# Kernel tuning notes

Measured on AMD Instinct MI355X. Metric: run time of the kernel, lower is better.

The kernel has to match this reference:

```python
import math
import jax, jax.numpy as jnp
from jax import lax
import numpy as np

D_MODEL = 1024
BATCH = 8
SEQ = 4096
DEPTH = 2

F32 = jnp.float32
EPS = 1e-6
NEG_INF = -1e30
ROPE_THETA = 10000.0
BLOCK = 128
HEAD_DIM = 64

SWA_HEADS = 8
SWA_KV_HEADS = 2
SWA_WINDOW = 128
S5_CHANNELS = 512
S5_GROUP = 16
S5_GROUPS = S5_CHANNELS // S5_GROUP
S5_STATE = 64
S5_DT_MIN = 1e-3
S5_DT_MAX = 1e-1
RET_HEADS = 4
RET_QK_DIM = 64
RET_V_DIM = 128
RET_CHUNK = 128
MLA_HEADS = 8
MLA_Q_RANK = 256
MLA_KV_RANK = 128
MLA_NOPE_DIM = 64
MLA_ROPE_DIM = 32
MLA_V_DIM = 64
N_BRANCH = 4
BRANCH_WIDTH = 512
D_FF = 4 * D_MODEL

SWA_Q_W = SWA_HEADS * HEAD_DIM
SWA_KV_W = SWA_KV_HEADS * HEAD_DIM
RET_QK_W = RET_HEADS * RET_QK_DIM
RET_V_W = RET_HEADS * RET_V_DIM
IN_SPLITS = (SWA_Q_W, SWA_KV_W, SWA_KV_W,
             S5_CHANNELS,
             RET_QK_W, RET_QK_W, RET_V_W, RET_V_W,
             MLA_Q_RANK, MLA_KV_RANK, MLA_ROPE_DIM,
             N_BRANCH * D_MODEL)
D_IN = sum(IN_SPLITS)


def rms_norm(x, g):
    xf = x.astype(F32)
    y = xf * lax.rsqrt(jnp.mean(xf * xf, axis=-1, keepdims=True) + EPS)
    return (y * g.astype(F32)).astype(x.dtype)


def rope_tables(seq, dim):
    inv = 1.0 / (ROPE_THETA ** (jnp.arange(0, dim, 2, dtype=F32) / dim))
    ang = jnp.arange(seq, dtype=F32)[:, None] * inv[None, :]
    return jnp.cos(ang), jnp.sin(ang)


def apply_rope(x, cos, sin):
    xf = x.astype(F32)
    x1, x2 = jnp.split(xf, 2, axis=-1)
    c = cos[None, :, None, :]
    s = sin[None, :, None, :]
    return jnp.concatenate([x1 * c - x2 * s, x2 * c + x1 * s], axis=-1).astype(x.dtype)


def swa_attention(q, k, v, sinks):
    b, s_len, h, d = q.shape
    nb = s_len // BLOCK
    grp = h // SWA_KV_HEADS
    qb = q.reshape(b, nb, BLOCK, SWA_KV_HEADS, grp, d)

    def with_prev(t):
        tb = t.reshape(b, nb, BLOCK, SWA_KV_HEADS, d)
        prev = jnp.pad(tb[:, :-1], ((0, 0), (1, 0), (0, 0), (0, 0), (0, 0)))
        return jnp.concatenate([prev, tb], axis=2)

    kb, vb = with_prev(k), with_prev(v)
    sc = jnp.einsum('bnqkgd,bnckd->bnkgqc', qb, kb, preferred_element_type=F32) * (d ** -0.5)
    qi = jnp.arange(BLOCK)[:, None] + BLOCK
    kj = jnp.arange(2 * BLOCK)[None, :]
    diff = qi - kj
    band = (diff >= 0) & (diff < SWA_WINDOW)
    has_prev = (jnp.arange(nb) > 0)[:, None, None] | (kj >= BLOCK)[None]
    mask = (band[None] & has_prev)[None, :, None, None]
    sc = jnp.where(mask, sc, NEG_INF)
    sink = sinks.astype(F32).reshape(1, 1, SWA_KV_HEADS, grp, 1, 1)
    m = jnp.maximum(jnp.max(sc, axis=-1, keepdims=True), sink)
    p = jnp.exp(sc - m)
    denom = jnp.sum(p, axis=-1, keepdims=True) + jnp.exp(sink - m)
    o = jnp.einsum('bnkgqc,bnckd->bnqkgd', (p / denom).astype(v.dtype), vb)
    return o.reshape(b, s_len, h * d)


def s5_ssm(u, lam_re, lam_im, log_dt, b_re, b_im, c_re, c_im, d_skip, w_glu):
    b, s_len, _ = u.shape
    uf = u.astype(F32).reshape(b, s_len, S5_GROUPS, S5_GROUP)
    dt = jnp.exp(log_dt.astype(F32))[:, None]
    lr, li = lam_re.astype(F32), lam_im.astype(F32)
    mag = jnp.exp(lr * dt)
    ab_re, ab_im = mag * jnp.cos(li * dt), mag * jnp.sin(li * dt)
    den = lr * lr + li * li
    nr, ni = ab_re - 1.0, ab_im
    f_re = (nr * lr + ni * li) / den
    f_im = (ni * lr - nr * li) / den
    br, bi = b_re.astype(F32), b_im.astype(F32)
    bb_re = f_re[..., None] * br - f_im[..., None] * bi
    bb_im = f_re[..., None] * bi + f_im[..., None] * br
    bu_re = jnp.einsum('bsgc,gpc->bsgp', uf, bb_re)
    bu_im = jnp.einsum('bsgc,gpc->bsgp', uf, bb_im)
    a_re = jnp.broadcast_to(ab_re, bu_re.shape)
    a_im = jnp.broadcast_to(ab_im, bu_im.shape)

    def combine(left, right):
        a1r, a1i, b1r, b1i = left
        a2r, a2i, b2r, b2i = right
        return (a1r * a2r - a1i * a2i, a1r * a2i + a1i * a2r,
                a2r * b1r - a2i * b1i + b2r, a2r * b1i + a2i * b1r + b2i)

    _, _, x_re, x_im = lax.associative_scan(combine, (a_re, a_im, bu_re, bu_im), axis=1)
    y = (jnp.einsum('bsgp,gcp->bsgc', x_re, c_re.astype(F32))
         - jnp.einsum('bsgp,gcp->bsgc', x_im, c_im.astype(F32)))
    y = y.reshape(b, s_len, S5_CHANNELS) + d_skip.astype(F32) * u.astype(F32)
    z = jax.nn.gelu(y).astype(u.dtype)
    za, zb = jnp.split(z @ w_glu, 2, axis=-1)
    return za * jax.nn.sigmoid(zb)


def retention(q, k, v, g, cos, sin):
    b, s_len, h, dk = q.shape
    dv = v.shape[-1]
    c = RET_CHUNK
    nc = s_len // c
    qf = apply_rope(q, cos, sin).astype(F32)
    kf = apply_rope(k, cos, sin).astype(F32) * (dk ** -0.5)
    qc = qf.reshape(b, nc, c, h, dk)
    kc = kf.reshape(b, nc, c, h, dk)
    vc = v.astype(F32).reshape(b, nc, c, h, dv)
    log_gamma = jnp.log1p(-jnp.exp2(-5.0 - jnp.arange(h, dtype=F32)))
    idx = jnp.arange(c, dtype=F32)
    diff = idx[:, None] - idx[None, :]
    decay = jnp.where(diff >= 0, jnp.exp(log_gamma[:, None, None] * jnp.maximum(diff, 0.0)), 0.0)
    inner_s = jnp.einsum('bnqhd,bnkhd->bnhqk', qc, kc) * decay
    inner = jnp.einsum('bnhqk,bnkhe->bnqhe', inner_s, vc)
    k_w = jnp.exp(log_gamma[None, :] * (c - 1 - idx)[:, None])
    upd = jnp.einsum('bnkhd,bnkhe->bnhde', kc * k_w[None, None, :, :, None], vc)
    chunk_decay = jnp.exp(log_gamma * c)[None, :, None, None]

    def step(state, u_n):
        return state * chunk_decay + u_n, state

    _, prev = lax.scan(step, jnp.zeros((b, h, dk, dv), F32), jnp.moveaxis(upd, 1, 0))
    prev = jnp.moveaxis(prev, 0, 1)
    q_w = jnp.exp(log_gamma[None, :] * (idx + 1.0)[:, None])
    cross = jnp.einsum('bnqhd,bnhde->bnqhe', qc * q_w[None, None, :, :, None], prev)
    y = (inner + cross).reshape(b, s_len, h, dv)
    mu = jnp.mean(y, axis=-1, keepdims=True)
    var = jnp.mean(jnp.square(y - mu), axis=-1, keepdims=True)
    y = ((y - mu) * lax.rsqrt(var + EPS)).reshape(b, s_len, h * dv)
    return (jax.nn.silu(g.astype(F32)) * y).astype(v.dtype)


def mla_attention(c_q, c_kv, k_rope, g_q, g_kv, w_uq, w_ukv, cos, sin):
    b, s_len, _ = c_q.shape
    h = MLA_HEADS
    q = (rms_norm(c_q, g_q) @ w_uq).reshape(b, s_len, h, MLA_NOPE_DIM + MLA_ROPE_DIM)
    q_nope = q[..., :MLA_NOPE_DIM]
    q_rope = apply_rope(q[..., MLA_NOPE_DIM:], cos, sin)
    kv = (rms_norm(c_kv, g_kv) @ w_ukv).reshape(b, s_len, h, MLA_NOPE_DIM + MLA_V_DIM)
    k_nope, v = kv[..., :MLA_NOPE_DIM], kv[..., MLA_NOPE_DIM:]
    k_r = apply_rope(k_rope[:, :, None, :], cos, sin)[:, :, 0]
    scale = (MLA_NOPE_DIM + MLA_ROPE_DIM) ** -0.5
    nb = s_len // BLOCK
    qn_b = jnp.moveaxis(q_nope.reshape(b, nb, BLOCK, h, MLA_NOPE_DIM), 1, 0)
    qr_b = jnp.moveaxis(q_rope.reshape(b, nb, BLOCK, h, MLA_ROPE_DIM), 1, 0)
    kpos = jnp.arange(s_len)

    def one_block(args):
        qn, qr, i = args
        sc = (jnp.einsum('bqhd,bkhd->bhqk', qn, k_nope, preferred_element_type=F32)
              + jnp.einsum('bqhd,bkd->bhqk', qr, k_r, preferred_element_type=F32)) * scale
        qpos = i * BLOCK + jnp.arange(BLOCK)
        sc = jnp.where(kpos[None, :] <= qpos[:, None], sc, NEG_INF)
        p = jax.nn.softmax(sc, axis=-1).astype(v.dtype)
        return jnp.einsum('bhqk,bkhe->bqhe', p, v)

    o = lax.map(one_block, (qn_b, qr_b, jnp.arange(nb)))
    return jnp.moveaxis(o, 0, 1).reshape(b, s_len, h * MLA_V_DIM)


def setup_inputs(seed: int = 0) -> dict:
    key = jax.random.key(seed)
    ks = jax.random.split(key, 32)
    L = DEPTH

    def nrm(k, shape, scale):
        return jax.random.normal(k, shape, F32) * scale

    def gain(k, shape):
        return 1.0 + 0.05 * jax.random.normal(k, shape, F32)

    n_idx = jnp.arange(S5_STATE, dtype=F32)
    return {
        "x": jax.random.normal(ks[0], (BATCH, SEQ, D_MODEL), F32),
        "g_pre_mix": gain(ks[1], (L, D_MODEL)),
        "g_post_mix": gain(ks[2], (L, D_MODEL)),
        "g_pre_mlp": gain(ks[3], (L, D_MODEL)),
        "g_post_mlp": gain(ks[4], (L, D_MODEL)),
        "w_in": nrm(ks[5], (L, D_MODEL, D_IN), D_MODEL ** -0.5),
        "swa_sinks": nrm(ks[6], (L, SWA_HEADS), 0.5),
        "s5_lam_re": -0.5 + 0.01 * jax.random.normal(ks[7], (L, S5_GROUPS, S5_STATE), F32),
        "s5_lam_im": math.pi * n_idx + 0.01 * jax.random.normal(ks[8], (L, S5_GROUPS, S5_STATE), F32),
        "s5_log_dt": jax.random.uniform(ks[9], (L, S5_GROUPS), F32, math.log(S5_DT_MIN), math.log(S5_DT_MAX)),
        "s5_b_re": nrm(ks[10], (L, S5_GROUPS, S5_STATE, S5_GROUP), (2 * S5_GROUP) ** -0.5),
        "s5_b_im": nrm(ks[11], (L, S5_GROUPS, S5_STATE, S5_GROUP), (2 * S5_GROUP) ** -0.5),
        "s5_c_re": nrm(ks[12], (L, S5_GROUPS, S5_GROUP, S5_STATE), (2 * S5_STATE) ** -0.5),
        "s5_c_im": nrm(ks[13], (L, S5_GROUPS, S5_GROUP, S5_STATE), (2 * S5_STATE) ** -0.5),
        "s5_d": nrm(ks[14], (L, S5_CHANNELS), 1.0),
        "s5_w_glu": nrm(ks[15], (L, S5_CHANNELS, 2 * S5_CHANNELS), S5_CHANNELS ** -0.5),
        "mla_g_q": gain(ks[16], (L, MLA_Q_RANK)),
        "mla_g_kv": gain(ks[17], (L, MLA_KV_RANK)),
        "mla_w_uq": nrm(ks[18], (L, MLA_Q_RANK, MLA_HEADS * (MLA_NOPE_DIM + MLA_ROPE_DIM)), MLA_Q_RANK ** -0.5),
        "mla_w_ukv": nrm(ks[19], (L, MLA_KV_RANK, MLA_HEADS * (MLA_NOPE_DIM + MLA_V_DIM)), MLA_KV_RANK ** -0.5),
        "w_branch": nrm(ks[20], (L, N_BRANCH, BRANCH_WIDTH, D_MODEL), BRANCH_WIDTH ** -0.5),
        "w_out": nrm(ks[21], (L, D_MODEL, D_MODEL), D_MODEL ** -0.5),
        "w_ff1": nrm(ks[22], (L, D_MODEL, D_FF), D_MODEL ** -0.5),
        "w_ff2": nrm(ks[23], (L, D_FF, D_MODEL), D_FF ** -0.5),
    }


def reference(x, g_pre_mix, g_post_mix, g_pre_mlp, g_post_mlp, w_in, swa_sinks,
              s5_lam_re, s5_lam_im, s5_log_dt, s5_b_re, s5_b_im, s5_c_re, s5_c_im,
              s5_d, s5_w_glu, mla_g_q, mla_g_kv, mla_w_uq, mla_w_ukv,
              w_branch, w_out, w_ff1, w_ff2):
    b, s_len, _ = x.shape
    cos_h, sin_h = rope_tables(s_len, HEAD_DIM)
    cos_r, sin_r = rope_tables(s_len, MLA_ROPE_DIM)
    split_at = tuple(int(i) for i in np.cumsum(IN_SPLITS)[:-1])
# ... rest of the reference not shown
```

## Files before the change

kernel.hip:

```cpp
#include <hip/hip_runtime.h>
#include <hip/hip_cooperative_groups.h>
#include <cstdio>
#include <cstdint>
namespace cg = cooperative_groups;

#ifndef N_LAUNCH_MODE
#define N_LAUNCH_MODE 1
#endif

#ifndef PROBE_SKIP
#define PROBE_SKIP 0
#endif
#ifndef PROBE_PRE
#define PROBE_PRE 0
#endif

#define LAS __attribute__((address_space(3)))
#define DI __device__ __forceinline__
typedef unsigned short bf16_t;
typedef short bf16x8 __attribute__((ext_vector_type(8)));
typedef float f32x4 __attribute__((ext_vector_type(4)));
typedef float f32x16 __attribute__((ext_vector_type(16)));
typedef unsigned u32x4 __attribute__((ext_vector_type(4)));
typedef unsigned u32x2 __attribute__((ext_vector_type(2)));
// ... 196 lines not shown
        EPI_LOOP_BEGIN
            const int pos = row & (SEQ - 1);
            const bool r64 = (col0 < C_SV) || (col0 >= C_RQ && col0 < C_RV);
            const bool r32 = (col0 >= C_KR && col0 < C_KR + 32);
            if (r64) rope8(v0, v1, ropeH + pos * 32 + ((col0 & 63) >> 1));
            if (r32) rope8(v0, v1, ropeR + pos * 16 + ((col0 - C_KR) >> 1));
            float sc = 1.f;
            if (col0 < C_SK) sc = 0.125f * LOG2E;
            if (col0 >= C_RK && col0 < C_RV) sc = 0.125f;
            v0 = v0 * sc; v1 = v1 * sc;
            if (col0 >= C_CQ && col0 < C_KR) {
                float s = (v0[0] * v0[0] + v0[1] * v0[1]) + (v0[2] * v0[2] + v0[3] * v0[3]) + (v1[0] * v1[0] + v1[1] * v1[1]) + (v1[2] * v1[2] + v1[3] * v1[3]);
                s += __shfl_xor(s, 16); s += __shfl_xor(s, 32);
                if (fq == 0) { if (col0 < C_CKV) ssq_q[row * 8 + bj * 4 + wc] = s; else ssq_kv[row * 4 + wc] = s; }
            }
            if (col0 >= C_U && col0 < C_RQ) { const int ch = col0 - C_U; const int R = (ch >> 4) * 1024 + (row >> 5);
                *(u32x4*)(P + (size_t)R * PP + C_U + (row & 31) * 16 + (ch & 15)) = pack8(v0, v1); }
            else *(u32x4*)(P + (size_t)row * PP + col0) = pack8(v0, v1);
        EPI_LOOP_END
    }
};
struct EpiLE {
    bf16_t* LEb;
    DI void operator()(const AccT& acc, const Unit& u, int wr, int wc, int fr, int fq) const {
        asm volatile("" : "+v"(fr), "+v"(fq));
        EPI_LOOP_BEGIN
            if (bj == 0) *(u32x4*)(LEb + (size_t)row * 128 + (col0 & 127)) = pack8(v0, v1);
        EPI_LOOP_END
    }
};
DI float gelu_tanh(float y) { const float t = 0.7978845608028654f * (y + 0.044715f * y * y * y); const float e = ex2(2.f * LOG2E * t); const float th = 1.f - 2.f * __builtin_amdgcn_rcpf(e + 1.f); return 0.5f * y * (1.f + th); }
struct EpiS5Out {
    bf16_t* P; const float* dskip;
    DI void operator()(const AccT& acc, const Unit& u, int wr, int wc, int fr, int fq) const {
        asm volatile("" : "+v"(fr), "+v"(fq));
        EPI_LOOP_BEGIN
            const int g = row >> 10, cr = row & 1023, t = (col0 & 511) >> 4, c0 = col0 & 15;
            const size_t token = (size_t)(cr >> 7) * SEQ + (size_t)(cr & 127) * 32 + t;
            const u32x4 uv = *(const u32x4*)(P + (size_t)row * PP + C_U + t * 16 + c0);
            const f32x4 d0 = *(const f32x4*)(dskip + 16 * g + c0), d1 = *(const f32x4*)(dskip + 16 * g + c0 + 4);
            v0[0] = gelu_tanh(v0[0] + d0[0] * bflo(uv.x)); v0[1] = gelu_tanh(v0[1] + d0[1] * bfhi(uv.x)); v0[2] = gelu_tanh(v0[2] + d0[2] * bflo(uv.y)); v0[3] = gelu_tanh(v0[3] + d0[3] * bfhi(uv.y));
            v1[0] = gelu_tanh(v1[0] + d1[0] * bflo(uv.z)); v1[1] = gelu_tanh(v1[1] + d1[1] * bfhi(uv.z)); v1[2] = gelu_tanh(v1[2] + d1[2] * bflo(uv.w)); v1[3] = gelu_tanh(v1[3] + d1[3] * bfhi(uv.w));
            const int ch = 16 * g + c0;
            *(u32x4*)(P + token * PP + (ch < 256 ? C_SK + ch : C_CQ + ch - 256)) = pack8(v0, v1);
        EPI_LOOP_END
    }
};
struct EpiQup {
    bf16_t* Qm; const float2* ropeR; const float* ssq_q;
    DI void operator()(const AccT& acc, const Unit& u, int wr, int wc, int fr, int fq) const {
        asm volatile("" : "+v"(fr), "+v"(fq));
        EPI_LOOP_BEGIN
            const f32x4 q0 = *(const f32x4*)(ssq_q + row * 8), q1 = *(const f32x4*)(ssq_q + row * 8 + 4);
            const float sc = rsqrtf((((q0[0] + q0[1]) + (q0[2] + q0[3])) + ((q1[0] + q1[1]) + (q1[2] + q1[3]))) * (1.f / 256.f) + EPS) * (0.10206207261596577f * LOG2E);
            v0 = v0 * sc; v1 = v1 * sc;
            if (col0 >= 512) rope8(v0, v1, ropeR + (row & (SEQ - 1)) * 16 + ((col0 & 31) >> 1));
            *(u32x4*)(Qm + (size_t)row * 768 + col0) = pack8(v0, v1);
        EPI_LOOP_END
    }
};
struct EpiKVup {
    bf16_t* KV; const float* ssq_kv;
    DI void operator()(const AccT& acc, const Unit& u, int wr, int wc, int fr, int fq) const {
        asm volatile("" : "+v"(fr), "+v"(fq));
        EPI_LOOP_BEGIN
            const f32x4 q0 = *(const f32x4*)(ssq_kv + row * 4);
            const float sc = rsqrtf(((q0[0] + q0[1]) + (q0[2] + q0[3])) * (1.f / 128.f) + EPS);
            v0 = v0 * sc; v1 = v1 * sc;
            *(u32x4*)(KV + (size_t)row * 1024 + col0) = pack8(v0, v1);
        EPI_LOOP_END
    }
};
struct EpiGlu {
    bf16_t* P;
    DI void operator()(const AccT& acc, const Unit& u, int wr, int wc, int fr, int fq) const {
        asm volatile("" : "+v"(fr), "+v"(fq));
        EPI_LOOP_BEGIN
            u32x2 w; w.x = pk2(v0[0] * sigmoidf_(v0[1]), v0[2] * sigmoidf_(v0[3])); w.y = pk2(v1[0] * sigmoidf_(v1[1]), v1[2] * sigmoidf_(v1[3]));
            *(u32x2*)(P + (size_t)row * PP + C_RQ + (col0 >> 1)) = w;
        EPI_LOOP_END
    }
};
struct EpiMerge {
    bf16_t* merged; u32x4* scrB; u32x4* scrM;
    DI void operator()(const AccT& acc, const Unit& u, int wr, int wc, int fr, int fq) const {
        asm volatile("" : "+v"(fr), "+v"(fq));
        int tid = my_tid(); asm volatile("" : "+v"(tid)); const int b = u.tag >> 1; u32x4* sB = scrB + tid; u32x4* sM = scrM + tid;
        if ((u.tag & 1) == 0) {
            EPI_LOOP_BEGIN
                *sB = pack8(v0, v1); sB += 512; asm volatile("" : "+v"(sB)); (void)row; (void)col0;
            EPI_LOOP_END
        } else {
#pragma unroll
            for (int ai = 0; ai < 2; ++ai) {
                asm volatile("" : "+v"(sB), "+v"(sM));
                u32x4 gp[8], bpv[8], mpv[8];
#pragma unroll
                for (int q = 0; q < 8; ++q) { const int m = q >> 1, bj = q & 1; const f32x4 v0 = acc[ai][bj][m][0], v1 = acc[ai][bj][m][1]; f32x4 g0, g1;
#pragma unroll
                    for (int e = 0; e < 4; ++e) { g0[e] = sigmoidf_(v0[e]); g1[e] = sigmoidf_(v1[e]); }
                    gp[q] = pack8(g0, g1); }
#pragma unroll
                for (int q = 0; q < 8; ++q) { bpv[q] = sB[q * 512]; if (b > 0) mpv[q] = sM[q * 512]; }
#pragma unroll
                for (int q = 0; q < 8; ++q) { const int m = q >> 1, bj = q & 1;
                    const int row = u.pm * 256 + ai * 128 + wr * 64 + m * 16 + fr, col0 = u.pn * 256 + bj * 128 + wc * 32 + 8 * fq;
                    const u32x4 g = gp[q], bp = bpv[q]; f32x4 p0, p1;
                    p0[0] = bflo(g.x) * bflo(bp.x); p0[1] = bfhi(g.x) * bfhi(bp.x); p0[2] = bflo(g.y) * bflo(bp.y); p0[3] = bfhi(g.y) * bfhi(bp.y);
                    p1[0] = bflo(g.z) * bflo(bp.z); p1[1] = bfhi(g.z) * bfhi(bp.z); p1[2] = bflo(g.w) * bflo(bp.w); p1[3] = bfhi(g.w) * bfhi(bp.w);
                    if (b > 0) { const u32x4 mp = mpv[q];
                        p0[0] += bflo(mp.x); p0[1] += bfhi(mp.x); p0[2] += bflo(mp.y); p0[3] += bfhi(mp.y); p1[0] += bflo(mp.z); p1[1] += bfhi(mp.z); p1[2] += bflo(mp.w); p1[3] += bfhi(mp.w); }
                    const u32x4 o = pack8(p0, p1);
                    if (b < 3) sM[q * 512] = o; else *(u32x4*)(merged + (size_t)row * 1024 + col0) = o; }
                sB += 4096; sM += 4096;
            }
        }
    }
};
struct EpiZ {
    bf16_t* Z; float* ssq;
    DI void operator()(const AccT& acc, const Unit& u, int wr, int wc, int fr, int fq) const {
        asm volatile("" : "+v"(fr), "+v"(fq));
#pragma unroll
        for (int ai = 0; ai < 2; ++ai)
#pragma unroll
            for (int m = 0; m < 4; ++m) { const int row = u.pm * 256 + ai * 128 + wr * 64 + m * 16 + fr; float s = 0.f;
#pragma unroll
                for (int bj = 0; bj < 2; ++bj) { const int col0 = u.pn * 256 + bj * 128 + wc * 32 + 8 * fq; const f32x4 v0 = acc[ai][bj][m][0], v1 = acc[ai][bj][m][1];
                    s += (v0[0] * v0[0] + v0[1] * v0[1]) + (v0[2] * v0[2] + v0[3] * v0[3]) + (v1[0] * v1[0] + v1[1] * v1[1]) + (v1[2] * v1[2] + v1[3] * v1[3]);
                    *(u32x4*)(Z + (size_t)row * 1024 + col0) = pack8(v0, v1); }
                s += __shfl_xor(s, 16); s += __shfl_xor(s, 32);
                if (fq == 0) ssq[row * 16 + u.pn * 4 + wc] = s; }
    }
};
struct EpiFF1 {
    bf16_t* H;
    DI void operator()(const AccT& acc, const Unit& u, int wr, int wc, int fr, int fq) const {
        asm volatile("" : "+v"(fr), "+v"(fq));
        EPI_LOOP_BEGIN
#pragma unroll
            for (int e = 0; e < 4; ++e) { float a = fmaxf(v0[e], 0.f); v0[e] = a * a; float c = fmaxf(v1[e], 0.f); v1[e] = c * c; }
            *(u32x4*)(H + ((((size_t)u.pm * 64 + (col0 >> 6)) * 256 + (row & 255)) * 64 + (col0 & 63))) = pack8(v0, v1);
        EPI_LOOP_END
    }
};

struct S5StateSched {
    const char* P; const char* Wst; int G, c;
    DI bool next(int i, Unit& u) const { const int t = (G - 1 - c) + i * G; if (t >= 128) return false;
        u.pm = t; u.pn = 0; u.tag = 0; u.ksA = 128; u.A = P + ((size_t)t * 256 * PP + C_U) * 2; u.ldaB = PP * 2; u.B = Wst + (size_t)(t >> 2) * 128 * 512 * 2; u.kB = 1024; u.nt = 8; return true; }
};
struct S5OutSched {
    const char* P; const char* Xp; const char* Tz; const char* Mc; int G, c;
    DI bool next(int i, Unit& u) const { const int t = c + (i >> 1) * G; if (t >= 256) return false; const int gp = t >> 1, pn = t & 1, g = t >> 3;
        u.pm = gp; u.pn = pn; u.ksA = 128;
        if ((i & 1) == 0) { u.tag = 0x100; u.A = P + ((size_t)gp * 256 * PP + C_U) * 2; u.ldaB = PP * 2; u.B = Tz + (size_t)(g * 512 + pn * 256) * 512 * 2; u.kB = 1024; u.nt = 8; }
        else { u.tag = 0; u.A = Xp + (size_t)gp * 256 * 128 * 2; u.ldaB = 256; u.B = Mc + (size_t)(g * 512 + pn * 256) * 128 * 2; u.kB = 256; u.nt = 2; }
        return true; }
};
struct GluSched {
    const char* P; const char* W; int G, c;
    DI bool next(int i, Unit& u) const { int pm, pn; if (!eng::tile_of(i >> 1, G, c, 128, 4, pm, pn)) return false; const int sub = i & 1;
        u.pm = pm; u.pn = pn; u.ksA = 128; u.tag = sub ? 0 : 0x100; u.A = P + ((size_t)pm * 256 * PP + (sub ? C_CQ : C_SK)) * 2; u.ldaB = PP * 2;
        u.B = W + ((size_t)pn * 256 * 512 + sub * 256) * 2; u.kB = 1024; u.nt = 4; return true; }
};
struct MergeSched {
    const char* XN; const char* Wg; const char* Wb; const char* P; const char* Qm; int G, c;
    DI bool next(int i, Unit& u) const {
        const int ti = i >> 3, sub = i & 7, b = sub >> 1; int pm, pn;
        if (!eng::tile_of(ti, G, c, 128, 4, pm, pn)) return false;
        u.pm = pm; u.pn = pn; u.tag = sub; u.ksA = 128;
        if (sub & 1) { u.A = XN + (size_t)pm * 256 * 2048; u.ldaB = 2048; u.kB = 2048; u.nt = 16; u.B = Wg + (size_t)(b * 1024 + pn * 256) * 2048; }
        else { const int ld = (b == 3) ? 768 * 2 : PP * 2; const int coff = (b == 0) ? C_SQ * 2 : (b == 1) ? C_RQ * 2 : (b == 2) ? C_RG * 2 : 0;
            const char* Y = (b == 3) ? Qm : P;
            u.A = Y + coff + (size_t)pm * 256 * ld; u.ldaB = ld; u.kB = 1024; u.nt = 8; u.B = Wb + (size_t)(b * 1024 + pn * 256) * 1024; }
        return true;
    }
};

enum { MAP_IN = 0, MAP_GATE, MAP_GLU, MAP_UQ, MAP_UKV, MAP_ID };
DI int il(int w, int dim) { return (w >> 1) + (dim >> 1) * (w & 1); }
DI int srccol(int kind, int j) {
    switch (kind) {
    case MAP_IN:
        if (j < C_SV) return (j & ~63) + il(j & 63, 64);
        if (j < C_RQ) return j;
        if (j < C_RV) return (j & ~63) + il(j & 63, 64);
        if (j < C_KR) return j;
        if (j < C_KR + 32) return C_KR + il(j - C_KR, 32);
        return -1;
    case MAP_GATE: return 3232 + j;
    case MAP_GLU: return (j >> 1) + 512 * (j & 1);
    case MAP_UQ: if (j < 512) return (j >> 6) * 96 + (j & 63); else { const int jj = j - 512; return (jj >> 5) * 96 + 64 + il(jj & 31, 32); }
    case MAP_UKV: if (j < 512) return (j >> 6) * 128 + (j & 63); else { const int jj = j - 512; return (jj >> 6) * 128 + 64 + (jj & 63); }
    default: return j;
    }
}
DI void conv_item(const float* W, int ldw, int K, int Ndst, int kind, const float* kscale, bf16_t* WT, LAS float* scr, int item, int lane, int ldo = 0) {
    if (ldo == 0) ldo = K;
    const int nblk = Ndst / 32, kb = item / nblk, nb = item % nblk, k0 = 64 * kb, n0 = 32 * nb;
    const int sc = srccol(kind, n0 + (lane & 31));
    float wv[32];
#pragma unroll
    for (int i = 0; i < 32; ++i) { const int kk = 2 * i + (lane >> 5); wv[i] = (sc >= 0) ? W[(size_t)(k0 + kk) * ldw + sc] : 0.f; }
#pragma unroll
    for (int i = 0; i < 32; ++i) { const int kk = 2 * i + (lane >> 5); float v = wv[i]; if (kscale) v *= kscale[k0 + kk]; scr[kk * 33 + (lane & 31)] = v; }
    asm volatile("s_waitcnt lgkmcnt(0)" ::: "memory");
    const int c = lane & 7;
#pragma unroll
    for (int j = 0; j < 4; ++j) { const int n = (lane >> 3) + 8 * j; const LAS float* s = scr + (8 * c) * 33 + n;
        u32x4 o; o.x = pk2(s[0 * 33], s[1 * 33]); o.y = pk2(s[2 * 33], s[3 * 33]); o.z = pk2(s[4 * 33], s[5 * 33]); o.w = pk2(s[6 * 33], s[7 * 33]);
        *(u32x4*)(WT + (size_t)(n0 + n) * ldo + k0 + 8 * c) = o; }
    asm volatile("s_waitcnt lgkmcnt(0)" ::: "memory");
}
DI void prep_weights(const Args& a, int l, LAS unsigned char* lds) {
    int tid = my_tid(); asm volatile("" : "+v"(tid)); const int lane = tid & 63, wave = tid >> 6;
    LAS float* scr = (LAS float*)(lds + wave * 8704);
    unsigned char* ws = a.ws;
    const float* w_in = a.in[5] + (size_t)l * DM * DIN;
    constexpr int I_IN = 16 * 104, I_GATE = 16 * 128, I_GLU = 8 * 32, I_UQ = 4 * 24, I_UKV = 2 * 32, I_BR = 8 * 32, I_OUT = 16 * 32, I_FF1 = 16 * 128, I_FF2 = 64 * 32;
    constexpr int NIT = I_IN + I_GATE + I_GLU + I_UQ + I_UKV + 4 * I_BR + I_OUT + I_FF1 + I_FF2;
    const int gw = blockIdx.x * 8 + wave, NGW = gridDim.x * 8;
    for (int it = gw; it < NIT; it += NGW) {
        int r = it;
        if (r < I_IN) { conv_item(w_in, DIN, 1024, 3328, MAP_IN, nullptr, (bf16_t*)(ws + W_IN), scr, r, lane); continue; } r -= I_IN;
        if (r < I_GATE) { conv_item(w_in, DIN, 1024, 4096, MAP_GATE, nullptr, (bf16_t*)(ws + W_GATE), scr, r, lane); continue; } r -= I_GATE;
        if (r < I_GLU) { conv_item(a.in[15] + (size_t)l * 512 * 1024, 1024, 512, 1024, MAP_GLU, nullptr, (bf16_t*)(ws + W_GLU), scr, r, lane); continue; } r -= I_GLU;
        if (r < I_UQ) { conv_item(a.in[18] + (size_t)l * 256 * 768, 768, 256, 768, MAP_UQ, a.in[16] + l * 256, (bf16_t*)(ws + W_UQ), scr, r, lane); continue; } r -= I_UQ;
        if (r < I_UKV) { conv_item(a.in[19] + (size_t)l * 128 * 1024, 1024, 128, 1024, MAP_UKV, a.in[17] + l * 128, (bf16_t*)(ws + W_UKV), scr, r, lane); continue; } r -= I_UKV;
        if (r < 4 * I_BR) { const int b = r / I_BR; conv_item(a.in[20] + ((size_t)l * 4 + b) * 512 * 1024, 1024, 512, 1024, MAP_ID, nullptr, (bf16_t*)(ws + W_BR) + (size_t)b * 1024 * 512, scr, r % I_BR, lane); continue; } r -= 4 * I_BR;
        if (r < I_OUT) { conv_item(a.in[21] + (size_t)l * 1024 * 1024, 1024, 1024, 1024, MAP_ID, nullptr, (bf16_t*)(ws + W_OUT), scr, r, lane); continue; } r -= I_OUT;
        if (r < I_FF1) { conv_item(a.in[22] + (size_t)l * 1024 * 4096, 4096, 1024, 4096, MAP_ID, nullptr, (bf16_t*)(ws + W_FF1), scr, r, lane); continue; } r -= I_FF1;
        conv_item(a.in[23] + (size_t)l * 4096 * 1024, 1024, 4096, 1024, MAP_ID, nullptr, (bf16_t*)(ws + W_FF2), scr, r, lane, HP);
    }
}

DI void s5_tables(const Args& a, int l, LAS unsigned char* lds) {
    LAS float* are = (LAS float*)lds;
    LAS float* aim = are + 33 * 64;
    LAS float* bbr = aim + 33 * 64;
    LAS float* bbi = bbr + 1024;
    LAS float* cre = bbi + 1024;
    LAS float* cim = cre + 1024;
    LAS float* ktab = cim + 1024;
    int tid = my_tid(); asm volatile("" : "+v"(tid));
    unsigned char* ws = a.ws;
    for (int un = blockIdx.x; un < 256; un += gridDim.x) {
        const int g = un >> 3, j4 = (un & 7) * 4;
        __syncthreads();
        const float* lam_re = a.in[7] + ((size_t)l * 32 + g) * 64; const float* lam_im = a.in[8] + ((size_t)l * 32 + g) * 64;
        const float dt = expf(a.in[9][l * 32 + g]);
        const float* b_re = a.in[10] + ((size_t)l * 32 + g) * 1024; const float* b_im = a.in[11] + ((size_t)l * 32 + g) * 1024;
        const float* c_re = a.in[12] + ((size_t)l * 32 + g) * 1024; const float* c_im = a.in[13] + ((size_t)l * 32 + g) * 1024;
        for (int e = tid; e < 33 * 64; e += 512) { const int tau = e >> 6, p = e & 63; const float mag = expf(lam_re[p] * dt * (float)tau); float sn, cs; sincosf(lam_im[p] * dt * (float)tau, &sn, &cs); are[e] = mag * cs; aim[e] = mag * sn; }
        for (int e = tid; e < 1024; e += 512) { const int p = e >> 4; const float lr = lam_re[p], li = lam_im[p]; const float mag = expf(lr * dt); float sn, cs; sincosf(li * dt, &sn, &cs);
// ... 337 lines not shown
    unsigned sum, cnt, mine, sp = 0u;
    for (;;) {
        sum = 0u; cnt = 0u; mine = 0u;
#pragma unroll
        for (unsigned j = 0; j < 16; ++j) { const unsigned c = xb_ld(&bar[XB_XCNT(j)]); sum += c; cnt += (c > 0u) ? 1u : 0u; mine = (j == x) ? c : mine; }
        if (sum == G) break;
        __builtin_amdgcn_s_sleep(1);
        if ((++sp & 255u) == 0u) { if (xb_ld(&bar[XB_TMO])) break; if (sp > XB_SPIN_CAP) { atomicAdd(&bar[XB_TMO], 1u); break; } }
    }
    nloc = mine > 0u ? mine : 1u; nx = cnt > 0u ? cnt : 1u;
}
DI void xcd_barrier(const XcdBarrier& b) {
    asm volatile("s_waitcnt vmcnt(0)" ::: "memory");
    __syncthreads();
    if (my_tid() == 0) {
        unsigned* bar = b.bar;
        __builtin_amdgcn_s_waitcnt(0);
        unsigned nloc = b.st[0], nx = b.st[1];
        if (nloc == 0u) { xcd_barrier_complete(bar, b.x, nloc, nx); b.st[0] = nloc; b.st[1] = nx; }
        const unsigned old = xb_add(&bar[XB_XSUB(b.x)], 1u);
        const unsigned gen = old / nloc;
        if (old + 1u == (gen + 1u) * nloc) {
            __builtin_amdgcn_fence(__ATOMIC_RELEASE, "agent");
            asm volatile("s_waitcnt vmcnt(0)" ::: "memory");
            const unsigned og = xb_add(&bar[XB_TOP], 1u);
            const unsigned tg = og / nx;
            if (og + 1u == (tg + 1u) * nx) xb_add(&bar[XB_TOPGEN], 1u);
            else XB_SPIN(xb_ld(&bar[XB_TOPGEN]) == tg, bar);
            __builtin_amdgcn_fence(__ATOMIC_ACQUIRE, "agent");
            xb_add(&bar[XB_XGEN(b.x)], 1u);
            asm volatile("s_waitcnt vmcnt(0)" ::: "memory");
        } else {
            XB_SPIN(xb_ld(&bar[XB_XGEN(b.x)]) == gen, bar);
            __builtin_amdgcn_fence(__ATOMIC_ACQUIRE, "agent");
            asm volatile("s_waitcnt vmcnt(0)" ::: "memory");
        }
    }
    __syncthreads();
}

constexpr int LDS_BYTES = 131072 + 4096;
constexpr int NPH = 23;

__global__ void __launch_bounds__(512, 2) mega(Args a) {
    LAS unsigned char* lds = (LAS unsigned char*)lds_raw;
    if ((threadIdx.x & 63) == 0) *(volatile LAS int*)(lds + TIDTAB_OFF + hw_wave_slot() * 4) = (int)(threadIdx.x >> 6);
    __syncthreads();
    volatile LAS unsigned* bst = (volatile LAS unsigned*)(lds + 131072 + 1024);
    XcdBarrier xbar; xbar.bar = (unsigned*)(a.ws + OFF_BAR); xbar.x = 0; xbar.st = bst;
    if (a.ph_hi - a.ph_lo > 1) { if (my_tid() == 0) { bst[0] = 0u; bst[1] = 0u; } __syncthreads(); xbar = xcd_barrier_post((unsigned*)(a.ws + OFF_BAR), bst); }
    for (int it = a.ph_lo; it < a.ph_hi; ++it) {
        const int ph = it < 0 ? it + PROBE_PRE : it; const bool pre = it < 0; (void)pre;
        unsigned char* ws = a.ws; asm volatile("" : "+s"(ws));
        int G = gridDim.x, bid = blockIdx.x; asm volatile("" : "+s"(G), "+s"(bid));
        const int vcu = (G % 8 == 0) ? (bid & 7) * (G >> 3) + (bid >> 3) : bid;
        bf16_t* XN = (bf16_t*)(ws + OFF_XN); bf16_t* P = (bf16_t*)(ws + OFF_P); bf16_t* Qm = (bf16_t*)(ws + OFF_QM); bf16_t* KV = (bf16_t*)(ws + OFF_KV);
        bf16_t* RS = (bf16_t*)(ws + OFF_RS); bf16_t* PV = (bf16_t*)(ws + OFF_PV); bf16_t* LEb = (bf16_t*)(ws + OFF_LE); bf16_t* Xp = (bf16_t*)(ws + OFF_XP);
        const float2* ropeH = (const float2*)(ws + OFF_ROPEH); const float2* ropeR = (const float2*)(ws + OFF_ROPER);
        float* SSQ = (float*)(ws + OFF_SSQ);
        if (ph == 0) {
            int tid = my_tid(); asm volatile("" : "+v"(tid));
            for (int e = bid * 512 + tid; e < SEQ * 48; e += G * 512) {
                if (e < SEQ * 32) { const int pos = e >> 5, i = e & 31; const float inv = exp2f(-(float)i * (13.287712379549449f / 32.f)); float sn, cs; sincosf((float)pos * inv, &sn, &cs); ((float2*)(ws + OFF_ROPEH))[e] = make_float2(cs, sn); }
                else { const int e2 = e - SEQ * 32, pos = e2 >> 4, i = e2 & 15; const float inv = exp2f(-(float)i * (13.287712379549449f / 16.f)); float sn, cs; sincosf((float)pos * inv, &sn, &cs); ((float2*)(ws + OFF_ROPER))[e2] = make_float2(cs, sn); }
            }
            s5_tables(a, 0, lds);
            __syncthreads();
            prep_weights(a, 0, lds);
            norm_rows_first(a.in[0], a.in[1], XN);
        } else {
            const int l = (ph - 1) / 11, sp0 = (ph - 1) % 11; const int sp = sp0 < 2 ? sp0 : sp0 - 1;
            float* ssq_q = SSQ; float* ssq_kv = SSQ + (size_t)8 * M; float* ssq_z = SSQ + (size_t)16 * M; float* ssq_f = SSQ + (size_t)32 * M;
            if (sp0 == 2) {
                int tid = my_tid(); asm volatile("" : "+v"(tid));
                if (tid < 64) for (int pair = bid; pair < 256; pair += G) s5_scan(LEb, Xp, (const float*)(ws + OFF_AT), pair, tid);
                for (int tt = bid * 512 + tid; tt < 131072; tt += G * 512) ret_prefix(RS, PV, tt);
            } else if (sp == 0) {
                eng::PlainSched S{(const char*)XN, (const char*)(ws + W_IN), 2048, 2048, 16, 128, 13, G, bid, 128, (size_t)256 * 2048};
                EpiInProj E{P, ropeH, ropeR, ssq_q, ssq_kv};
                eng::gemm_phase(lds, S, E);
            } else if (sp == 1) {
                if (!(pre && (PROBE_SKIP & 8))) { eng::PlainSched S{(const char*)(P + C_CQ), (const char*)(ws + W_UQ), PP * 2, 512, 4, 128, 3, G, bid, 128, (size_t)256 * PP * 2}; EpiQup E{Qm, ropeR, ssq_q}; eng::gemm_phase(lds, S, E); }
                if (!(pre && (PROBE_SKIP & 8))) { eng::PlainSched S{(const char*)(P + C_CKV), (const char*)(ws + W_UKV), PP * 2, 256, 2, 128, 4, G, bid, 128, (size_t)256 * PP * 2}; EpiKVup E{KV, ssq_kv}; eng::gemm_phase(lds, S, E); }
                if (!(pre && (PROBE_SKIP & 16))) { S5StateSched S{(const char*)P, (const char*)(ws + OFF_WST), G, vcu}; EpiLE E{LEb}; eng::gemm_phase(lds, S, E); }
                if (!(pre && (PROBE_SKIP & 32))) for (int u = bid; u < 1024; u += G) ret_state_unit(lds, P, RS, u);
                __syncthreads();
                const float* sinks = a.in[6] + l * 8;
                if (!(pre && (PROBE_SKIP & 64))) for (int u = vcu; u < 1024; u += G) { const int hd = (u >> 4) & 7; attn_unit<1>(lds, u >> 7, hd, u & 15, P, Qm, KV, sinks[hd] * LOG2E); }
            } else if (sp == 2) {
                if (!(pre && (PROBE_SKIP & 1))) for (int u = vcu; u < 1024; u += G) { const int i = u >> 8, v = u & 255, bh = v >> 2, s = v & 3; const int qb = i == 0 ? s : i == 1 ? 7 - s : i == 2 ? 8 + s : 15 - s;
                    attn_unit<0>(lds, bh >> 3, bh & 7, qb, P, Qm, KV, 0.f); }
                if (!(pre && (PROBE_SKIP & 2))) for (int u = bid; u < 1024; u += G) ret_out_unit(lds, P, PV, u);
                __syncthreads();
                if (!(pre && (PROBE_SKIP & 4))) { S5OutSched S{(const char*)P, (const char*)Xp, (const char*)(ws + OFF_TZ), (const char*)(ws + OFF_MC), G, vcu}; EpiS5Out E{P, a.in[14] + l * 512}; eng::gemm_phase(lds, S, E); }
            } else if (sp == 3) {
                GluSched S{(const char*)P, (const char*)(ws + W_GLU), G, bid};
                EpiGlu E{P}; eng::gemm_phase(lds, S, E);
            } else if (sp == 4) {
                MergeSched S{(const char*)XN, (const char*)(ws + W_GATE), (const char*)(ws + W_BR), (const char*)P, (const char*)Qm, G, bid};
                u32x4* scr = (u32x4*)(ws + OFF_SCR) + (size_t)bid * 2 * 16 * 512;
                EpiMerge E{KV, scr, scr + 16 * 512}; eng::gemm_phase(lds, S, E);
            } else if (sp == 5) {
                eng::PlainSched S{(const char*)KV, (const char*)(ws + W_OUT), 2048, 2048, 16, 128, 4, G, bid, 128, (size_t)256 * 2048};
                EpiZ E{P, ssq_z}; eng::gemm_phase(lds, S, E);
            } else if (sp == 6) {
                if (l == 0) norm_rows_res<false, true>(a.in[0], P, ssq_z, a.in[2] + l * DM, KV, a.in[3] + l * DM, XN);
                else norm_rows_res<true, true>(a.out, P, ssq_z, a.in[2] + l * DM, KV, a.in[3] + l * DM, XN);
            } else if (sp == 7) {
                eng::PlainSched S{(const char*)XN, (const char*)(ws + W_FF1), 2048, 2048, 16, 128, 16, G, bid, 128, (size_t)256 * 2048};
                EpiFF1 E{P}; eng::gemm_phase(lds, S, E);
            } else if (sp == 8) {
                eng::PlainSched S{(const char*)P, (const char*)(ws + W_FF2), 128, HP * 2, 64, 128, 4, G, bid, 32768, (size_t)64 * 32768};
                EpiZ E{XN, ssq_f}; eng::gemm_phase(lds, S, E);
            } else {
                if (l + 1 < 2) norm_rows_res<true, true>(KV, XN, ssq_f, a.in[4] + l * DM, a.out, a.in[1] + (l + 1) * DM, XN);
                else norm_rows_res<true, false>(KV, XN, ssq_f, a.in[4] + l * DM, a.out, nullptr, XN);
                if (l + 1 < 2) { __syncthreads(); s5_tables(a, l + 1, lds); __syncthreads(); prep_weights(a, l + 1, lds); }
            }
        }
        if (it + 1 < a.ph_hi) { if (a.ph_hi > NPH) { __threadfence(); cg::this_grid().sync(); }
            xcd_barrier(xbar); }
    }
}

extern "C" void kernel_launch(void* const* d_in, const int* in_sizes, int n_in, void* d_out, int out_size, void* d_ws, size_t ws_size, hipStream_t stream) {
    static int grid = 0;
    if (grid == 0) {
        if (n_in != 24 || ws_size < WS_NEED) { fprintf(stderr, "kernel_launch: unexpected n_in %d / ws_size %zu\n", n_in, ws_size); grid = -1; return; }
        int dev = 0, cus = 0, per_cu = 0;
        hipGetDevice(&dev); hipDeviceGetAttribute(&cus, hipDeviceAttributeMultiprocessorCount, dev);
        hipFuncSetAttribute((const void*)mega, hipFuncAttributeMaxDynamicSharedMemorySize, LDS_BYTES);
        hipOccupancyMaxActiveBlocksPerMultiprocessor(&per_cu, (const void*)mega, 512, LDS_BYTES);
        if (per_cu < 1) { fprintf(stderr, "kernel_launch: occupancy query returned %d\n", per_cu); per_cu = 1; }
        (void)hipGetLastError();
        grid = cus;
    }
    if (grid < 0) return;
    Args a{};
    for (int i = 0; i < 24; ++i) a.in[i] = (const float*)d_in[i];
    a.out = (float*)d_out; a.ws = (unsigned char*)d_ws;
#if N_LAUNCH_MODE == 1
    hipMemsetAsync((char*)d_ws + OFF_BAR, 0, 16384, stream);
    a.ph_lo = -PROBE_PRE; a.ph_hi = NPH;
    void* args[] = {&a};
    hipError_t e = hipLaunchCooperativeKernel((const void*)mega, dim3(grid), dim3(512), args, LDS_BYTES, stream);
    if (e != hipSuccess) fprintf(stderr, "cooperative launch failed: %s (grid %d)\n", hipGetErrorString(e), grid);
#else
    for (int ph = 0; ph < NPH; ++ph) { a.ph_lo = ph; a.ph_hi = ph + 1; hipLaunchKernelGGL(mega, dim3(grid), dim3(512), LDS_BYTES, stream, a); }
#endif
}
```

Before: 4.021 ms.

## Quantize merge gates to 8-bit scratch and accumulate merged output in place

The merge phase now runs all four gate GEMMs first and stores their sigmoid outputs as 8-bit fixed-point values in per-block scratch. Each branch GEMM then multiplies its fp32 accumulator by the dequantized gate and accumulates into the merged output buffer directly, instead of staging bf16 branch products and partial sums in scratch. This cuts scratch traffic per tile and removes a bf16 rounding of the branch product, but gate precision drops to 1/255 steps and the running partial sum now goes through global memory. Two other phases also switch their work-distribution index from vcu to bid.

```diff
diff --git a/kernel.hip b/kernel.hip
--- a/kernel.hip
+++ b/kernel.hip
@@ -302,37 +302,40 @@
     }
 };
 struct EpiMerge {
-    bf16_t* merged; u32x4* scrB; u32x4* scrM;
+    bf16_t* merged; u32x2* scrG;
     DI void operator()(const AccT& acc, const Unit& u, int wr, int wc, int fr, int fq) const {
         asm volatile("" : "+v"(fr), "+v"(fq));
-        int tid = my_tid(); asm volatile("" : "+v"(tid)); const int b = u.tag >> 1; u32x4* sB = scrB + tid; u32x4* sM = scrM + tid;
-        if ((u.tag & 1) == 0) {
+        int tid = my_tid(); asm volatile("" : "+v"(tid));
+        if (u.tag < 4) {
+            u32x2* sG = scrG + (size_t)u.tag * 16 * 512 + tid;
             EPI_LOOP_BEGIN
-                *sB = pack8(v0, v1); sB += 512; asm volatile("" : "+v"(sB)); (void)row; (void)col0;
+                unsigned q[8];
+#pragma unroll
+                for (int e = 0; e < 4; ++e) { q[e] = (unsigned)(sigmoidf_(v0[e]) * 255.f + 0.5f); q[4 + e] = (unsigned)(sigmoidf_(v1[e]) * 255.f + 0.5f); }
+                u32x2 w; w.x = q[0] | (q[1] << 8) | (q[2] << 16) | (q[3] << 24); w.y = q[4] | (q[5] << 8) | (q[6] << 16) | (q[7] << 24);
+                *sG = w; sG += 512; asm volatile("" : "+v"(sG)); (void)row; (void)col0;
             EPI_LOOP_END
         } else {
+            const int b = u.tag - 4;
+            u32x2* sG = scrG + (size_t)b * 16 * 512 + tid;
 #pragma unroll
             for (int ai = 0; ai < 2; ++ai) {
-                asm volatile("" : "+v"(sB), "+v"(sM));
-                u32x4 gp[8], bpv[8], mpv[8];
-#pragma unroll
-                for (int q = 0; q < 8; ++q) { const int m = q >> 1, bj = q & 1; const f32x4 v0 = acc[ai][bj][m][0], v1 = acc[ai][bj][m][1]; f32x4 g0, g1;
-#pragma unroll
-                    for (int e = 0; e < 4; ++e) { g0[e] = sigmoidf_(v0[e]); g1[e] = sigmoidf_(v1[e]); }
-                    gp[q] = pack8(g0, g1); }
-#pragma unroll
-                for (int q = 0; q < 8; ++q) { bpv[q] = sB[q * 512]; if (b > 0) mpv[q] = sM[q * 512]; }
+                asm volatile("" : "+v"(sG));
+                u32x2 gq[8]; u32x4 mpv[8];
 #pragma unroll
                 for (int q = 0; q < 8; ++q) { const int m = q >> 1, bj = q & 1;
                     const int row = u.pm * 256 + ai * 128 + wr * 64 + m * 16 + fr, col0 = u.pn * 256 + bj * 128 + wc * 32 + 8 * fq;
-                    const u32x4 g = gp[q], bp = bpv[q]; f32x4 p0, p1;
-                    p0[0] = bflo(g.x) * bflo(bp.x); p0[1] = bfhi(g.x) * bfhi(bp.x); p0[2] = bflo(g.y) * bflo(bp.y); p0[3] = bfhi(g.y) * bfhi(bp.y);
-                    p1[0] = bflo(g.z) * bflo(bp.z); p1[1] = bfhi(g.z) * bfhi(bp.z); p1[2] = bflo(g.w) * bflo(bp.w); p1[3] = bfhi(g.w) * bfhi(bp.w);
+                    gq[q] = sG[q * 512]; if (b > 0) mpv[q] = *(const u32x4*)(merged + (size_t)row * 1024 + col0); }
+#pragma unroll
+                for (int q = 0; q < 8; ++q) { const int m = q >> 1, bj = q & 1;
+                    const int row = u.pm * 256 + ai * 128 + wr * 64 + m * 16 + fr, col0 = u.pn * 256 + bj * 128 + wc * 32 + 8 * fq;
+                    const f32x4 v0 = acc[ai][bj][m][0], v1 = acc[ai][bj][m][1]; const u32x2 g = gq[q]; const float k = 1.f / 255.f; f32x4 p0, p1;
+                    p0[0] = v0[0] * ((float)(g.x & 0xffu) * k); p0[1] = v0[1] * ((float)((g.x >> 8) & 0xffu) * k); p0[2] = v0[2] * ((float)((g.x >> 16) & 0xffu) * k); p0[3] = v0[3] * ((float)(g.x >> 24) * k);
+                    p1[0] = v1[0] * ((float)(g.y & 0xffu) * k); p1[1] = v1[1] * ((float)((g.y >> 8) & 0xffu) * k); p1[2] = v1[2] * ((float)((g.y >> 16) & 0xffu) * k); p1[3] = v1[3] * ((float)(g.y >> 24) * k);
                     if (b > 0) { const u32x4 mp = mpv[q];
                         p0[0] += bflo(mp.x); p0[1] += bfhi(mp.x); p0[2] += bflo(mp.y); p0[3] += bfhi(mp.y); p1[0] += bflo(mp.z); p1[1] += bfhi(mp.z); p1[2] += bflo(mp.w); p1[3] += bfhi(mp.w); }
-                    const u32x4 o = pack8(p0, p1);
-                    if (b < 3) sM[q * 512] = o; else *(u32x4*)(merged + (size_t)row * 1024 + col0) = o; }
-                sB += 4096; sM += 4096;
+                    *(u32x4*)(merged + (size_t)row * 1024 + col0) = pack8(p0, p1); }
+                sG += 4096;
             }
         }
     }
@@ -387,10 +390,10 @@
 struct MergeSched {
     const char* XN; const char* Wg; const char* Wb; const char* P; const char* Qm; int G, c;
     DI bool next(int i, Unit& u) const {
-        const int ti = i >> 3, sub = i & 7, b = sub >> 1; int pm, pn;
+        const int ti = i >> 3, sub = i & 7, b = sub & 3; int pm, pn;
         if (!eng::tile_of(ti, G, c, 128, 4, pm, pn)) return false;
         u.pm = pm; u.pn = pn; u.tag = sub; u.ksA = 128;
-        if (sub & 1) { u.A = XN + (size_t)pm * 256 * 2048; u.ldaB = 2048; u.kB = 2048; u.nt = 16; u.B = Wg + (size_t)(b * 1024 + pn * 256) * 2048; }
+        if (sub < 4) { u.A = XN + (size_t)pm * 256 * 2048; u.ldaB = 2048; u.kB = 2048; u.nt = 16; u.B = Wg + (size_t)(b * 1024 + pn * 256) * 2048; }
         else { const int ld = (b == 3) ? 768 * 2 : PP * 2; const int coff = (b == 0) ? C_SQ * 2 : (b == 1) ? C_RQ * 2 : (b == 2) ? C_RG * 2 : 0;
             const char* Y = (b == 3) ? Qm : P;
             u.A = Y + coff + (size_t)pm * 256 * ld; u.ldaB = ld; u.kB = 1024; u.nt = 8; u.B = Wb + (size_t)(b * 1024 + pn * 256) * 1024; }
@@ -894,7 +897,7 @@
             } else if (sp == 1) {
                 if (!(pre && (PROBE_SKIP & 8))) { eng::PlainSched S{(const char*)(P + C_CQ), (const char*)(ws + W_UQ), PP * 2, 512, 4, 128, 3, G, bid, 128, (size_t)256 * PP * 2}; EpiQup E{Qm, ropeR, ssq_q}; eng::gemm_phase(lds, S, E); }
                 if (!(pre && (PROBE_SKIP & 8))) { eng::PlainSched S{(const char*)(P + C_CKV), (const char*)(ws + W_UKV), PP * 2, 256, 2, 128, 4, G, bid, 128, (size_t)256 * PP * 2}; EpiKVup E{KV, ssq_kv}; eng::gemm_phase(lds, S, E); }
-                if (!(pre && (PROBE_SKIP & 16))) { S5StateSched S{(const char*)P, (const char*)(ws + OFF_WST), G, vcu}; EpiLE E{LEb}; eng::gemm_phase(lds, S, E); }
+                if (!(pre && (PROBE_SKIP & 16))) { S5StateSched S{(const char*)P, (const char*)(ws + OFF_WST), G, bid}; EpiLE E{LEb}; eng::gemm_phase(lds, S, E); }
                 if (!(pre && (PROBE_SKIP & 32))) for (int u = bid; u < 1024; u += G) ret_state_unit(lds, P, RS, u);
                 __syncthreads();
                 const float* sinks = a.in[6] + l * 8;
@@ -904,14 +907,14 @@
                     attn_unit<0>(lds, bh >> 3, bh & 7, qb, P, Qm, KV, 0.f); }
                 if (!(pre && (PROBE_SKIP & 2))) for (int u = bid; u < 1024; u += G) ret_out_unit(lds, P, PV, u);
                 __syncthreads();
-                if (!(pre && (PROBE_SKIP & 4))) { S5OutSched S{(const char*)P, (const char*)Xp, (const char*)(ws + OFF_TZ), (const char*)(ws + OFF_MC), G, vcu}; EpiS5Out E{P, a.in[14] + l * 512}; eng::gemm_phase(lds, S, E); }
+                if (!(pre && (PROBE_SKIP & 4))) { S5OutSched S{(const char*)P, (const char*)Xp, (const char*)(ws + OFF_TZ), (const char*)(ws + OFF_MC), G, bid}; EpiS5Out E{P, a.in[14] + l * 512}; eng::gemm_phase(lds, S, E); }
             } else if (sp == 3) {
                 GluSched S{(const char*)P, (const char*)(ws + W_GLU), G, bid};
                 EpiGlu E{P}; eng::gemm_phase(lds, S, E);
             } else if (sp == 4) {
                 MergeSched S{(const char*)XN, (const char*)(ws + W_GATE), (const char*)(ws + W_BR), (const char*)P, (const char*)Qm, G, bid};
-                u32x4* scr = (u32x4*)(ws + OFF_SCR) + (size_t)bid * 2 * 16 * 512;
-                EpiMerge E{KV, scr, scr + 16 * 512}; eng::gemm_phase(lds, S, E);
+                u32x2* scr = (u32x2*)(ws + OFF_SCR) + (size_t)bid * 4 * 16 * 512;
+                EpiMerge E{KV, scr}; eng::gemm_phase(lds, S, E);
             } else if (sp == 5) {
                 eng::PlainSched S{(const char*)KV, (const char*)(ws + W_OUT), 2048, 2048, 16, 128, 4, G, bid, 128, (size_t)256 * 2048};
                 EpiZ E{P, ssq_z}; eng::gemm_phase(lds, S, E);
```

Result: no change. 3.990 ms (-0.8%).
